# Kernel tuning notes

Hardware: AMD Instinct MI355X
Metric: run time of the kernel (lower is better)

## Reference

```python
"""Hybrid decoder layer: macaron half-step SwiGLU -> parallel head-group token mixing
(differential attention with ALiBi | stick-breaking attention) -> macaron half-step SwiGLU.
Every sub-layer uses sandwich RMSNorm and adaLN shift/scale/gate from a per-sequence vector c.

Inputs:  x (BATCH, SEQ, D_MODEL) float32, c (BATCH, D_MODEL) float32, per-layer parameters
         stacked over a leading DEPTH axis.
Output:  (BATCH, SEQ, D_MODEL)
"""
import jax, jax.numpy as jnp
from jax import lax
import numpy as np

D_MODEL = 1024
BATCH = 4
SEQ = 8192
DEPTH = 1

HEAD_DIM = 64
DIFF_HEADS = 4
DIFF_V_DIM = 2 * HEAD_DIM
SB_HEADS = 8
D_DIFF = DIFF_HEADS * DIFF_V_DIM
D_SB = SB_HEADS * HEAD_DIM
D_MIX = D_DIFF + D_SB
D_FF = 2816
BLOCK_Q = 128
N_MOD = 9
RMS_EPS = 1e-6
FFN_RES_WEIGHT = 0.5
MIX_RES_WEIGHT = 1.0


def rms_norm(x, gain):
    xf = x.astype(jnp.float32)
    y = xf * lax.rsqrt(jnp.mean(xf * xf, axis=-1, keepdims=True) + RMS_EPS)
    return (y * gain.astype(jnp.float32)).astype(x.dtype)


def swiglu(h, w_gate, w_up, w_down):
    return (jax.nn.silu(h @ w_gate) * (h @ w_up)) @ w_down


def sandwich(x, f, g_pre, g_post, shift, scale, gate, res_w):
    h = rms_norm(x, g_pre) * (1.0 + scale[:, None, :]) + shift[:, None, :]
    y = rms_norm(f(h), g_post)
    return x + res_w * gate[:, None, :] * y


def alibi_slopes(n):
    return 2.0 ** (-8.0 * jnp.arange(1, n + 1, dtype=jnp.float32) / n)


def hybrid_mixer(h, w_in, w_out, lam_q1, lam_k1, lam_q2, lam_k2, diff_subln, sb_beta, lambda_init):
    B, S, _ = h.shape
    nb = S // BLOCK_Q
    scale = 1.0 / np.sqrt(HEAD_DIM).astype(np.float32)
    proj = h @ w_in
    dq, dk, dv, sq, sk, sv = jnp.split(proj, 6, axis=-1)
    dq = dq.reshape(B, S, DIFF_HEADS, 2, HEAD_DIM)
    dk = dk.reshape(B, S, DIFF_HEADS, 2, HEAD_DIM)
    dv = dv.reshape(B, S, DIFF_HEADS, DIFF_V_DIM)
    sq = sq.reshape(B, S, SB_HEADS, HEAD_DIM)
    sk = sk.reshape(B, S, SB_HEADS, HEAD_DIM)
    sv = sv.reshape(B, S, SB_HEADS, HEAD_DIM)

    f32 = jnp.float32
    lam = (jnp.exp(jnp.sum(lam_q1.astype(f32) * lam_k1.astype(f32)))
           - jnp.exp(jnp.sum(lam_q2.astype(f32) * lam_k2.astype(f32))) + lambda_init)
    slopes = alibi_slopes(DIFF_HEADS)
    key_pos = jnp.arange(S)

    dq_blk = dq.reshape(B, nb, BLOCK_Q, DIFF_HEADS, 2, HEAD_DIM).transpose(1, 0, 2, 3, 4, 5)
    sq_blk = sq.reshape(B, nb, BLOCK_Q, SB_HEADS, HEAD_DIM).transpose(1, 0, 2, 3, 4)

    def block(args):
        i, q_d, q_s = args
        q_pos = i * BLOCK_Q + jnp.arange(BLOCK_Q)
        dist = q_pos[:, None] - key_pos[None, :]
        s_d = jnp.einsum('bqhcd,bkhcd->bhcqk', q_d, dk).astype(f32) * scale
        s_d = s_d - slopes[None, :, None, None, None] * dist.astype(f32)
        s_d = jnp.where(dist >= 0, s_d, -jnp.inf)
        p = jax.nn.softmax(s_d, axis=-1)
        w_diff = p[:, :, 0] - lam * p[:, :, 1]
        o_d = jnp.einsum('bhqk,bkhe->bqhe', w_diff.astype(dv.dtype), dv)
        z = jnp.einsum('bqhd,bkhd->bhqk', q_s, sk).astype(f32) * scale
        strict = dist > 0
        log_beta = jax.nn.log_sigmoid(z)
        log_1m = jnp.where(strict, jax.nn.log_sigmoid(-z), 0.0)
        suffix = lax.cumsum(log_1m, axis=3, reverse=True) - log_1m
        att = jnp.where(strict, jnp.exp(log_beta + suffix), 0.0)
        o_s = jnp.einsum('bhqk,bkhd->bqhd', att.astype(sv.dtype), sv)
        return o_d, o_s

    o_d, o_s = lax.map(block, (jnp.arange(nb), dq_blk, sq_blk))
    o_d = o_d.transpose(1, 0, 2, 3, 4).reshape(B, S, DIFF_HEADS, DIFF_V_DIM)
    o_s = o_s.transpose(1, 0, 2, 3, 4).reshape(B, S, D_SB)
    o_d = (rms_norm(o_d, diff_subln) * (1.0 - lambda_init)).reshape(B, S, D_DIFF)
    o_s = rms_norm(o_s, sb_beta)
    return jnp.concatenate([o_d, o_s], axis=-1) @ w_out


def setup_inputs(seed: int = 0) -> dict:
    key = jax.random.key(seed)
    ks = jax.random.split(key, 24)
    f32 = jnp.float32
    nrm = lambda k, shape, s: jax.random.normal(k, shape, f32) * s
    gain = lambda k, n: 1.0 + nrm(k, (DEPTH, n), 0.02)
    D = D_MODEL
    return {
        "x": nrm(ks[0], (BATCH, SEQ, D), 1.0),
        "c": nrm(ks[1], (BATCH, D), 1.0),
        "w_ada": nrm(ks[2], (DEPTH, D, N_MOD * D), 0.5 * D ** -0.5),
        "b_ada": nrm(ks[3], (DEPTH, N_MOD * D), 0.01),
        "ffn1_g_pre": gain(ks[4], D),
        "ffn1_g_post": gain(ks[5], D),
        "ffn1_w_gate": nrm(ks[6], (DEPTH, D, D_FF), D ** -0.5),
        "ffn1_w_up": nrm(ks[7], (DEPTH, D, D_FF), D ** -0.5),
        "ffn1_w_down": nrm(ks[8], (DEPTH, D_FF, D), D_FF ** -0.5),
        "mix_g_pre": gain(ks[9], D),
        "mix_g_post": gain(ks[10], D),
        "w_in": nrm(ks[11], (DEPTH, D, 3 * D_MIX), D ** -0.5),
        "w_out": nrm(ks[12], (DEPTH, D_MIX, D), D_MIX ** -0.5),
        "lam_q1": nrm(ks[13], (DEPTH, HEAD_DIM), 0.1),
        "lam_k1": nrm(ks[14], (DEPTH, HEAD_DIM), 0.1),
        "lam_q2": nrm(ks[15], (DEPTH, HEAD_DIM), 0.1),
        "lam_k2": nrm(ks[16], (DEPTH, HEAD_DIM), 0.1),
        "diff_subln": gain(ks[17], DIFF_V_DIM),
        "sb_beta": gain(ks[18], D_SB),
        "ffn2_g_pre": gain(ks[19], D),
        "ffn2_g_post": gain(ks[20], D),
        "ffn2_w_gate": nrm(ks[21], (DEPTH, D, D_FF), D ** -0.5),
        "ffn2_w_up": nrm(ks[22], (DEPTH, D, D_FF), D ** -0.5),
        "ffn2_w_down": nrm(ks[23], (DEPTH, D_FF, D), D_FF ** -0.5),
    }


def reference(x, c, w_ada, b_ada, ffn1_g_pre, ffn1_g_post, ffn1_w_gate, ffn1_w_up, ffn1_w_down,
              mix_g_pre, mix_g_post, w_in, w_out, lam_q1, lam_k1, lam_q2, lam_k2, diff_subln, sb_beta,
              ffn2_g_pre, ffn2_g_post, ffn2_w_gate, ffn2_w_up, ffn2_w_down):
    for l in range(DEPTH):
        lambda_init = 0.8 - 0.6 * float(np.exp(-0.3 * l))
        mod = jax.nn.silu(c) @ w_ada[l] + b_ada[l]
        (sh1, sc1, g1, sh2, sc2, g2, sh3, sc3, g3) = jnp.split(mod, N_MOD, axis=-1)
        x = sandwich(x, lambda h: swiglu(h, ffn1_w_gate[l], ffn1_w_up[l], ffn1_w_down[l]),
                     ffn1_g_pre[l], ffn1_g_post[l], sh1, sc1, g1, FFN_RES_WEIGHT)
        x = sandwich(x, lambda h: hybrid_mixer(h, w_in[l], w_out[l], lam_q1[l], lam_k1[l], lam_q2[l],
                                               lam_k2[l], diff_subln[l], sb_beta[l], lambda_init),
                     mix_g_pre[l], mix_g_post[l], sh2, sc2, g2, MIX_RES_WEIGHT)
        x = sandwich(x, lambda h: swiglu(h, ffn2_w_gate[l], ffn2_w_up[l], ffn2_w_down[l]),
                     ffn2_g_pre[l], ffn2_g_post[l], sh3, sc3, g3, FFN_RES_WEIGHT)
    return x
```

## Files before the change

kernel.hip:

```cpp
#include <hip/hip_runtime.h>
#include <hip/hip_cooperative_groups.h>
#include <cstdio>
#include <cstdint>
#include <cmath>
namespace cg = cooperative_groups;
namespace pg8 {
#define PG8_LAS __attribute__((address_space(3)))
typedef unsigned short bf16_t;
typedef short bf16x8 __attribute__((ext_vector_type(8)));
typedef float f32x4 __attribute__((ext_vector_type(4)));
typedef unsigned u32x4 __attribute__((ext_vector_type(4)));
constexpr int BM = 256, BK = 64, HALF = 128, HTB = HALF * BK * 2  , STAGE_BYTES = 8 * HTB, NXCD = 8, WGM = 8;

__host__ __device__ __forceinline__ int lds_byte(int r, int c) { const int st = (r >> 4) * 2 + (c >> 5), rr = r & 15, cc = c & 31, ob = rr * 64 + cc * 2; return st * 1024 + (ob ^ (((ob >> 9) & 1) << 5)); }
__host__ __device__ __forceinline__ void stage_rc(int b, int& R, int& C) { const int st = b / 1024, sb = b % 1024, swz = sb ^ (((sb >> 9) & 1) << 5); R = (st >> 1) * 16 + swz / 64; C = (st & 1) * 32 + (swz % 64) / 2; }
__host__ __device__ __forceinline__ int perm32(int rho) { const int n = rho >> 4, i = rho & 15; return 8 * (i >> 2) + 4 * n + (i & 3); }

struct Unit { int pm, pn; };
struct Gemm { const bf16_t* A; const bf16_t* Bt; int M, N, K; };

struct StaticOrder {
    int nM, nN, nwg, G, c, wgm, rev;
    __host__ __device__ void init(int M, int N, int G_, int c_, int wgm_ = WGM, int rev_ = 0) { nM = M / BM; nN = N / BM; nwg = nM * nN; G = G_; c = c_; wgm = wgm_; rev = rev_; }
    __host__ __device__ bool next(int i, Unit& u) const {
// ... 268 lines not shown
__device__ __forceinline__ unsigned cvtpk_c(float lo, float hi) { const f32x2 v = {lo, hi}; const bf16x2_t b = __builtin_convertvector(v, bf16x2_t); return __builtin_bit_cast(unsigned, b); }
__device__ __forceinline__ bf16x8 pack8(const f32x16& p, int b) {
    u32x4 w; w.x = cvtpk_c(p[b], p[b + 1]); w.y = cvtpk_c(p[b + 2], p[b + 3]); w.z = cvtpk_c(p[b + 4], p[b + 5]); w.w = cvtpk_c(p[b + 6], p[b + 7]);
    return __builtin_bit_cast(bf16x8, w);
}
#define MFMA32(a, b, c) __builtin_amdgcn_mfma_f32_32x32x16_bf16((a), (b), (c), 0, 0, 0)
__device__ __forceinline__ float max3f(float a, float b, float c) { float r; asm("v_max3_f32 %0, %1, %2, %3" : "=v"(r) : "v"(a), "v"(b), "v"(c)); return r; }
__device__ __forceinline__ float xhalf_max(float m) { auto rr = __builtin_amdgcn_permlane32_swap(__float_as_uint(m), __float_as_uint(m), false, false); return fmaxf(__uint_as_float(rr[0]), __uint_as_float(rr[1])); }
__device__ __forceinline__ float xhalf_sum(float m) { auto rr = __builtin_amdgcn_permlane32_swap(__float_as_uint(m), __float_as_uint(m), false, false); return __uint_as_float(rr[0]) + __uint_as_float(rr[1]); }

template <int MODE, int DV>
__device__ __forceinline__ void attn_unit(LAS unsigned char* lds, const bf16* __restrict__ QK, int qcol, int kcol, const bf16* __restrict__ Vt,
                                          size_t rowbase, int qb, float slope2, float kinfa, float kinfb, float* __restrict__ Of, bf16* __restrict__ Ob, int ocol) {
    constexpr int NDB = DV / 32, NVC = DV / 64, NACC = NDB;
    int tid_l = threadIdx.x; asm volatile("" : "+v"(tid_l));
    const int tid = tid_l, lane = tid & 63, r32 = lane & 31, hi = lane >> 5;
    const int wid = __builtin_amdgcn_readfirstlane(tid >> 6);
    const int q0 = qb * 256, tw0 = q0 + 32 * wid, t = tw0 + r32;
    const int NT = 4 * qb + 4;
    bf16x8 qf[4];
    { const bf16* qp = QK + (rowbase + t) * 2048 + qcol + hi * 8;
#pragma unroll
      for (int ds = 0; ds < 4; ++ds) qf[ds] = *(const GAS bf16x8*)(qp + ds * 16); }
    float rowc = 0.f;
    if (MODE == 0) {
        float sa = 0.f, sb2 = 0.f;
#pragma unroll
        for (int ds = 0; ds < 4; ++ds) { const u32x4 w = __builtin_bit_cast(u32x4, qf[ds]);
            const float e0 = __uint_as_float(w.x << 16), e1 = __uint_as_float(w.x & 0xffff0000u), e2 = __uint_as_float(w.y << 16), e3 = __uint_as_float(w.y & 0xffff0000u);
            const float e4 = __uint_as_float(w.z << 16), e5 = __uint_as_float(w.z & 0xffff0000u), e6 = __uint_as_float(w.w << 16), e7 = __uint_as_float(w.w & 0xffff0000u);
            const float q2 = (e0 * e0 + e1 * e1) + (e2 * e2 + e3 * e3) + (e4 * e4 + e5 * e5) + (e6 * e6 + e7 * e7);
            if (ds < 2) sa += q2; else sb2 += q2; }
        sa = xhalf_sum(sa); sb2 = xhalf_sum(sb2);
        rowc = (sqrtf(sa * kinfa) + sqrtf(sb2 * kinfb)) * 1.02f;
    }
    const int krow = tid >> 3, kch = tid & 7;
    const bf16* ksrc = QK + (rowbase + krow) * 2048 + kcol + kch * 8;
    const unsigned kdst = krow * KSTR + kch * 16;
    const bf16* vsrc = Vt + (size_t)krow * SEQ + kch * 8;
    const unsigned vdst = KBUFB + krow * KSTR + kch * 16;
    const unsigned koff = r32 * KSTR + hi * 16;
    LAS unsigned* flags = (LAS unsigned*)(lds + FLAG_OFF);

    f32x16 o[NACC];
#pragma unroll
    for (int d = 0; d < NACC; ++d)
#pragma unroll
        for (int r = 0; r < 16; ++r) o[d][r] = 0.f;
    float mrun = 0.f, carry = 0.f, lrun = 0.f;
    bool wdone = false, first = true;
    bf16x8 ut0, ut1, uone;
    { const u32x4 c = {0x3F803F80u, 0x3F803F80u, 0x3F803F80u, 0x3F803F80u}; uone = __builtin_bit_cast(bf16x8, c); }
    if (MODE == 1) {
        u32x4 a, b;
        unsigned e0[8], e1[8];
#pragma unroll
        for (int j = 0; j < 8; ++j) { const int jj = 8 * (j >> 2) + 4 * hi + (j & 3); e0[j] = (jj > r32) ? 0x3F80u : 0u; e1[j] = (16 + jj > r32) ? 0x3F80u : 0u; }
        a.x = e0[0] | (e0[1] << 16); a.y = e0[2] | (e0[3] << 16); a.z = e0[4] | (e0[5] << 16); a.w = e0[6] | (e0[7] << 16);
        b.x = e1[0] | (e1[1] << 16); b.y = e1[2] | (e1[3] << 16); b.z = e1[4] | (e1[5] << 16); b.w = e1[6] | (e1[7] << 16);
        ut0 = __builtin_bit_cast(bf16x8, a); ut1 = __builtin_bit_cast(bf16x8, b);
    }
    u32x4 kreg[2], vreg[2][NVC];
#define ATT_LOAD(set_, kt_) do { kreg[set_] = *(const GAS u32x4*)(ksrc + (size_t)(kt_) * 64 * 2048); \
        _Pragma("unroll") for (int i_ = 0; i_ < NVC; ++i_) vreg[set_][i_] = *(const GAS u32x4*)(vsrc + (size_t)i_ * 64 * SEQ + (kt_) * 64); } while (0)
#define ATT_STORE(set_, stg_) do { *(LAS u32x4*)(lds + (stg_) * STAGEB + kdst) = kreg[set_]; \
        _Pragma("unroll") for (int i_ = 0; i_ < NVC; ++i_) *(LAS u32x4*)(lds + (stg_) * STAGEB + vdst + i_ * 64 * KSTR) = vreg[set_][i_]; } while (0)
    ATT_LOAD(0, NT - 1); ATT_LOAD(1, (NT - 2 > 0) ? NT - 2 : 0); ATT_STORE(0, 0);
    __syncthreads();
    int kt = NT - 1; bool fin = false;
    for (;;) {
#pragma unroll
      for (int hh = 0; hh < 2; ++hh) {
        const bool hasn = (kt > 0);
        ATT_LOAD(hh, (kt - 2 > 0) ? kt - 2 : 0);
        const int k0 = kt * 64;
        const LAS unsigned char* sb = lds + hh * STAGEB;
        const bool active = ((MODE == 0) ? (k0 <= tw0 + 31) : (k0 < tw0 + 31)) && !wdone;
        if (active) {
            f32x16 p0, p1;
            if (MODE == 0) {
                const float bb = slope2 * (float)(k0 + 4 * hi - t) - mrun;
#pragma unroll
                for (int r = 0; r < 16; ++r) { const float c = __builtin_fmaf(slope2, (float)((r & 3) + 8 * (r >> 2)), bb); p0[r] = c; p1[r] = __builtin_fmaf(slope2, 32.0f, c); }
            } else {
#pragma unroll
                for (int r = 0; r < 16; ++r) { p0[r] = 0.f; p1[r] = 0.f; }
            }
#pragma unroll
            for (int ds = 0; ds < 4; ++ds) {
                const bf16x8 k0f = *(const LAS bf16x8*)(sb + koff + ds * 32);
                const bf16x8 k1f = *(const LAS bf16x8*)(sb + koff + 32 * KSTR + ds * 32);
                p0 = MFMA32(k0f, qf[ds], p0); p1 = MFMA32(k1f, qf[ds], p1);
            }
            const bool diag = (MODE == 0) ? (k0 + 63 > tw0) : (k0 + 63 >= tw0);
            bf16x8 pf0, pf1, pf2, pf3;
            if (MODE == 0) {
                if (diag) {
#pragma unroll
                    for (int r = 0; r < 16; ++r) { const int key = k0 + crow(r, hi); if (key > t) p0[r] = -INFINITY; if (key + 32 > t) p1[r] = -INFINITY; }
                }
                float mx;
                { float a0 = max3f(p0[0], p0[1], p0[2]), a1 = max3f(p0[3], p0[4], p0[5]), a2 = max3f(p0[6], p0[7], p0[8]), a3 = max3f(p0[9], p0[10], p0[11]);
                  float a4 = max3f(p0[12], p0[13], p0[14]), a5 = max3f(p0[15], p1[0], p1[1]), a6 = max3f(p1[2], p1[3], p1[4]), a7 = max3f(p1[5], p1[6], p1[7]);
                  float a8 = max3f(p1[8], p1[9], p1[10]), a9 = max3f(p1[11], p1[12], p1[13]), a10 = max3f(p1[14], p1[15], a0);
                  a1 = max3f(a1, a2, a3); a4 = max3f(a4, a5, a6); a7 = max3f(a7, a8, a9);
                  mx = xhalf_max(max3f(max3f(a1, a4, a7), a10, a10)); }
                if (first || __any(mx > 6.0f)) {
                    const float dl = first ? mx : fmaxf(mx, 0.f);
#pragma unroll
                    for (int r = 0; r < 16; ++r) { p0[r] -= dl; p1[r] -= dl; }
                    mrun += dl;
                    if (!first) { const float alpha = __builtin_amdgcn_exp2f(-dl); lrun *= alpha;
#pragma unroll
                        for (int d = 0; d < NACC; ++d)
#pragma unroll
                            for (int r = 0; r < 16; ++r) o[d][r] *= alpha; }
                    first = false;
                }
#pragma unroll
                for (int r = 0; r < 16; ++r) { p0[r] = __builtin_amdgcn_exp2f(p0[r]); p1[r] = __builtin_amdgcn_exp2f(p1[r]); }
                { float s0 = p0[0] + p1[0], s1 = p0[1] + p1[1], s2 = p0[2] + p1[2], s3 = p0[3] + p1[3];
#pragma unroll
                  for (int r = 4; r < 16; r += 4) { s0 += p0[r] + p1[r]; s1 += p0[r + 1] + p1[r + 1]; s2 += p0[r + 2] + p1[r + 2]; s3 += p0[r + 3] + p1[r + 3]; }
                  lrun += (s0 + s1) + (s2 + s3); }
                pf0 = pack8(p0, 0); pf1 = pack8(p0, 8); pf2 = pack8(p1, 0); pf3 = pack8(p1, 8);
                wdone = __all(rowc - slope2 * (float)(t - k0 + 1) < mrun - 32.0f) != 0;
            } else {
                float ts = 0.f;
                f32x16 l0, l1;
#pragma unroll
                for (int r = 0; r < 16; ++r) {
                    { const float z = p0[r]; const float e = __builtin_amdgcn_exp2f(-fabsf(z)); const float sp = fmaxf(-z, 0.f) + __builtin_amdgcn_logf(1.0f + e);
                      const float lb = -sp; float lm = lb - z; if (diag && !(k0 + crow(r, hi) < t)) lm = 0.f; l0[r] = lm; ts += lm; p0[r] = lb + carry; }
                    { const float z = p1[r]; const float e = __builtin_amdgcn_exp2f(-fabsf(z)); const float sp = fmaxf(-z, 0.f) + __builtin_amdgcn_logf(1.0f + e);
                      const float lb = -sp; float lm = lb - z; if (diag && !(k0 + 32 + crow(r, hi) < t)) lm = 0.f; l1[r] = lm; ts += lm; p1[r] = lb + carry; }
                }
                const bf16x8 L0a = pack8(l0, 0), L0b = pack8(l0, 8), L1a = pack8(l1, 0), L1b = pack8(l1, 8);
                p0 = MFMA32(ut0, L0a, p0); p0 = MFMA32(ut1, L0b, p0); p0 = MFMA32(uone, L1a, p0); p0 = MFMA32(uone, L1b, p0);
                p1 = MFMA32(ut0, L1a, p1); p1 = MFMA32(ut1, L1b, p1);
#pragma unroll
                for (int r = 0; r < 16; ++r) {
                    float a0 = __builtin_amdgcn_exp2f(p0[r]), a1 = __builtin_amdgcn_exp2f(p1[r]);
                    if (diag) { if (!(k0 + crow(r, hi) < t)) a0 = 0.f; if (!(k0 + 32 + crow(r, hi) < t)) a1 = 0.f; }
                    p0[r] = a0; p1[r] = a1;
                }
                ts = xhalf_sum(ts);
                carry += ts;
                pf0 = pack8(p0, 0); pf1 = pack8(p0, 8); pf2 = pack8(p1, 0); pf3 = pack8(p1, 8);
                wdone = __all(carry < THR) != 0;
            }
#pragma unroll
            for (int d = 0; d < NDB; ++d) {
                const LAS unsigned char* vb = sb + KBUFB + d * 32 * KSTR + koff;
                const bf16x8 v0 = *(const LAS bf16x8*)(vb), v1 = *(const LAS bf16x8*)(vb + 32), v2 = *(const LAS bf16x8*)(vb + 64), v3 = *(const LAS bf16x8*)(vb + 96);
                o[d] = MFMA32(v0, pf0, o[d]); o[d] = MFMA32(v1, pf1, o[d]); o[d] = MFMA32(v2, pf2, o[d]); o[d] = MFMA32(v3, pf3, o[d]);
            }
        }
        if (hasn) ATT_STORE(hh ^ 1, hh ^ 1);
        if (lane == 0) flags[hh * 8 + wid] = wdone ? 1u : 0u;
        __syncthreads();
        if (!hasn) { fin = true; break; }
        { const unsigned f = flags[hh * 8 + (lane & 7)]; if (__all(f != 0u)) { fin = true; break; } }
        --kt;
      }
      if (fin) break;
    }
#undef ATT_LOAD
#undef ATT_STORE
    if (MODE == 0) {
        const float inv = 1.0f / xhalf_sum(lrun);
        bf16* op = (bf16*)Of + (rowbase + t) * 1024 + ocol + 4 * hi;
#pragma unroll
        for (int d = 0; d < NDB; ++d)
#pragma unroll
            for (int g = 0; g < 4; ++g) { u32x2 w; w.x = pk_bf16(o[d][4 * g] * inv, o[d][4 * g + 1] * inv); w.y = pk_bf16(o[d][4 * g + 2] * inv, o[d][4 * g + 3] * inv); *(GAS u32x2*)(op + 32 * d + 8 * g) = w; }
    } else {
        bf16* op = Ob + (rowbase + t) * 512 + ocol + 4 * hi;
#pragma unroll
        for (int d = 0; d < NDB; ++d)
#pragma unroll
            for (int g = 0; g < 4; ++g) { u32x2 w; w.x = pk_bf16(o[d][4 * g], o[d][4 * g + 1]); w.y = pk_bf16(o[d][4 * g + 2], o[d][4 * g + 3]); *(GAS u32x2*)(op + 32 * d + 8 * g) = w; }
    }
}
#undef MFMA32
}

#define XB_TMO      128
#define XB_XCNT(j)  (256  + 64 * (j))
#define XB_XSUB(j)  (1280 + 64 * (j))
#define XB_XGEN(j)  (2304 + 64 * (j))
#define XB_TOP      3328
#define XB_TOPGEN   3392
#define XCD_BAR_WORDS 3456
#define XB_SPIN_CAP (1u << 18)

__device__ __forceinline__ unsigned xb_ld(unsigned* p)              { return __hip_atomic_load(p, __ATOMIC_RELAXED, __HIP_MEMORY_SCOPE_AGENT); }
__device__ __forceinline__ unsigned xb_add(unsigned* p, unsigned v) { return __hip_atomic_fetch_add(p, v, __ATOMIC_RELAXED, __HIP_MEMORY_SCOPE_AGENT); }
__device__ __forceinline__ unsigned xb_xcc_id() { return (unsigned)__builtin_amdgcn_s_getreg((3 << 11) | 20) & 0xFu; }
#define XB_SPIN(cond, bar) do { unsigned _sp = 0; while (cond) { __builtin_amdgcn_s_sleep(1); \
    if ((++_sp & 255u) == 0u) { if (xb_ld(&(bar)[XB_TMO])) break; if (_sp > XB_SPIN_CAP) { atomicAdd(&(bar)[XB_TMO], 1u); break; } } } } while (0)

struct XcdBarrier {
    unsigned* bar; unsigned x;
    volatile LAS unsigned* st;
};

__device__ __forceinline__ XcdBarrier xcd_barrier_post(unsigned* bar, volatile LAS unsigned* st) {
    XcdBarrier b; b.bar = bar; b.x = xb_xcc_id(); b.st = st;
    if (threadIdx.x == 0) (void)xb_add(&bar[XB_XCNT(b.x)], 1u);
    return b;
}
__device__ __forceinline__ void xcd_barrier_complete(unsigned* bar, unsigned x, unsigned& nloc, unsigned& nx) {
    const unsigned G = gridDim.x * gridDim.y * gridDim.z;
    unsigned sum, cnt, mine, sp = 0u;
    for (;;) {
        sum = 0u; cnt = 0u; mine = 0u;
#pragma unroll
        for (unsigned j = 0; j < 16; ++j) { const unsigned c = xb_ld(&bar[XB_XCNT(j)]); sum += c; cnt += (c > 0u) ? 1u : 0u; mine = (j == x) ? c : mine; }
        if (sum == G) break;
        __builtin_amdgcn_s_sleep(1);
        if ((++sp & 255u) == 0u) { if (xb_ld(&bar[XB_TMO])) break; if (sp > XB_SPIN_CAP) { atomicAdd(&bar[XB_TMO], 1u); break; } }
    }
    nloc = mine > 0u ? mine : 1u; nx = cnt > 0u ? cnt : 1u;
}

__device__ __forceinline__ void xcd_barrier(const XcdBarrier& b) {
    asm volatile("s_waitcnt vmcnt(0)" ::: "memory");
    __syncthreads();
    if (threadIdx.x == 0) {
        unsigned* bar = b.bar;
        __builtin_amdgcn_s_waitcnt(0);
        unsigned nloc = b.st[0], nx = b.st[1];
        if (nloc == 0u) { xcd_barrier_complete(bar, b.x, nloc, nx); b.st[0] = nloc; b.st[1] = nx; }
        const unsigned old = xb_add(&bar[XB_XSUB(b.x)], 1u);
        const unsigned gen = old / nloc;
        if (old + 1u == (gen + 1u) * nloc) {
            __builtin_amdgcn_fence(__ATOMIC_RELEASE, "agent");
            asm volatile("s_waitcnt vmcnt(0)" ::: "memory");
            const unsigned og = xb_add(&bar[XB_TOP], 1u);
            const unsigned tg = og / nx;
            if (og + 1u == (tg + 1u) * nx) xb_add(&bar[XB_TOPGEN], 1u);
            else XB_SPIN(xb_ld(&bar[XB_TOPGEN]) == tg, bar);
            __builtin_amdgcn_fence(__ATOMIC_ACQUIRE, "agent");
            xb_add(&bar[XB_XGEN(b.x)], 1u);
            asm volatile("s_waitcnt vmcnt(0)" ::: "memory");
        } else {
            XB_SPIN(xb_ld(&bar[XB_XGEN(b.x)]) == gen, bar);
            __builtin_amdgcn_fence(__ATOMIC_ACQUIRE, "agent");
            asm volatile("s_waitcnt vmcnt(0)" ::: "memory");
        }
    }
    __syncthreads();
}

#ifndef WGM_GU
#define WGM_GU 4
#endif
#ifndef WGM_N1K
#define WGM_N1K 4
#endif
#ifndef WGM_IN
#define WGM_IN 4
#endif
#ifndef PHASE_MASK
#define PHASE_MASK 0xFFFF
#endif
#define PH(n) (((PHASE_MASK) >> (n)) & 1)
#ifndef DUP_MASK
#define DUP_MASK 0
#endif
#ifndef ATT_DUP
#define ATT_DUP 0
#endif
#define REP(n) for (int rep_ = 0; rep_ < 1 + (((DUP_MASK) >> (n)) & 1); ++rep_)
#ifndef ATT_PASS_MASK
#define ATT_PASS_MASK 3
#endif
struct Args { const float* in[24]; float* out; unsigned char* ws; };

__device__ __forceinline__ void transpose_item(const float* __restrict__ W, int K, int N, bf16* __restrict__ WT, int mode, LAS float* scr, int item, int lane) {
    const int nblk = N / 32, kb = item / nblk, nb = item % nblk, k0 = 64 * kb, n0 = 32 * nb;
#pragma unroll
    for (int i = 0; i < 8; ++i) { const int kk = 8 * i + (lane >> 3), nq = 4 * (lane & 7);
        const f32x4 v = __builtin_nontemporal_load((const GAS f32x4*)(W + (size_t)(k0 + kk) * N + n0 + nq)); LAS float* d = scr + kk * 33 + nq; d[0] = v.x; d[1] = v.y; d[2] = v.z; d[3] = v.w; }
    asm volatile("s_waitcnt lgkmcnt(0)" ::: "memory");
    const int c = lane & 7;
#pragma unroll
    for (int j = 0; j < 4; ++j) { const int n = (lane >> 3) + 8 * j; const LAS float* s = scr + (8 * c) * 33 + n;
        u32x4 o; o.x = pk_bf16(s[0 * 33], s[1 * 33]); o.y = pk_bf16(s[2 * 33], s[3 * 33]); o.z = pk_bf16(s[4 * 33], s[5 * 33]); o.w = pk_bf16(s[6 * 33], s[7 * 33]);
        const int ng = n0 + n; const int nr = (mode == 0) ? ng : (256 * (ng >> 7) + (ng & 127) + (mode == 2 ? 128 : 0));
        *(GAS u32x4*)(WT + (size_t)nr * K + k0 + 8 * c) = o; }
    asm volatile("s_waitcnt lgkmcnt(0)" ::: "memory");
}

template <bool HAS_F, bool HAS_H, bool XIN_B = false, bool XOUT_B = false>
__device__ __forceinline__ void rowpass(const void* xin_, const bf16* __restrict__ Fb, void* xout_, bf16* __restrict__ H,
                                        const float* __restrict__ gpost, const float* __restrict__ modp, int gi  , float resw,
                                        const float* __restrict__ gpre, int sci, int shi, int gw, int lane) {
    constexpr int RPW = M / 2048;
    const int row_lo = gw * RPW; const int b = row_lo / SEQ;
    const float* mb = modp + (size_t)b * (NMOD * DM);
    f32x4 Cg[4], A[4], Sh[4];
#pragma unroll
    for (int j = 0; j < 4; ++j) { const int col = 256 * j + 4 * lane;
        if (HAS_F) { const f32x4 g = *(const GAS f32x4*)(mb + gi * DM + col), gp = *(const GAS f32x4*)(gpost + col); Cg[j] = g * gp * resw; }
        if (HAS_H) { const f32x4 s = *(const GAS f32x4*)(mb + sci * DM + col), gp = *(const GAS f32x4*)(gpre + col); A[j] = gp * (s + 1.0f); Sh[j] = *(const GAS f32x4*)(mb + shi * DM + col); } }
// ... 33 lines not shown
                *(GAS u32x2*)(H + (size_t)row * DM + 256 * j + 4 * lane) = w; }
        }
    }
}
#undef RP_LDX

__device__ __forceinline__ void rowpass_attn(const float* __restrict__ Od, const bf16* __restrict__ Os, bf16* __restrict__ H, const float* __restrict__ subln,
                                             const float* __restrict__ sbeta, float lam, int gw, int lane) {
    constexpr int RPW = M / 2048;
    const int hd = lane >> 4, e0 = 8 * (lane & 15);
    const f32x4 sl0 = *(const GAS f32x4*)(subln + e0), sl1 = *(const GAS f32x4*)(subln + e0 + 4);
    const f32x4 be0 = *(const GAS f32x4*)(sbeta + 8 * lane), be1 = *(const GAS f32x4*)(sbeta + 8 * lane + 4);
#define RA_UNPK(W_, V_) do { V_[0] = __uint_as_float(W_.x << 16); V_[1] = __uint_as_float(W_.x & 0xffff0000u); V_[2] = __uint_as_float(W_.y << 16); V_[3] = __uint_as_float(W_.y & 0xffff0000u); \
        V_[4] = __uint_as_float(W_.z << 16); V_[5] = __uint_as_float(W_.z & 0xffff0000u); V_[6] = __uint_as_float(W_.w << 16); V_[7] = __uint_as_float(W_.w & 0xffff0000u); } while (0)
    const int row_lo = gw * RPW;
    u32x4 n0 = __builtin_nontemporal_load((const GAS u32x4*)((const bf16*)Od + (size_t)row_lo * 1024 + hd * 256 + e0)), n1 = __builtin_nontemporal_load((const GAS u32x4*)((const bf16*)Od + (size_t)row_lo * 1024 + hd * 256 + 128 + e0));
    u32x4 ns = __builtin_nontemporal_load((const GAS u32x4*)(Os + (size_t)row_lo * 512 + 8 * lane));
    for (int row = row_lo; row < row_lo + RPW; ++row) {
        const u32x4 w0 = n0, w1 = n1, ws = ns;
        { const int rn = (row + 1 < row_lo + RPW) ? row + 1 : row;
          n0 = __builtin_nontemporal_load((const GAS u32x4*)((const bf16*)Od + (size_t)rn * 1024 + hd * 256 + e0)); n1 = __builtin_nontemporal_load((const GAS u32x4*)((const bf16*)Od + (size_t)rn * 1024 + hd * 256 + 128 + e0));
          ns = __builtin_nontemporal_load((const GAS u32x4*)(Os + (size_t)rn * 512 + 8 * lane)); }
        float a0[8], a1[8], v[8], sv[8];
        RA_UNPK(w0, a0); RA_UNPK(w1, a1); RA_UNPK(ws, sv);
        float ss = 0.f, s2 = 0.f;
#pragma unroll
        for (int i = 0; i < 8; ++i) { v[i] = a0[i] - a1[i] * lam; ss += v[i] * v[i]; s2 += sv[i] * sv[i]; }
        ss = row16_sum(ss);
        const float rstd = 0.8f / sqrtf(ss * (1.0f / 128.0f) + RMS_EPS);
        u32x4 od; od.x = pk_bf16(v[0] * rstd * sl0.x, v[1] * rstd * sl0.y); od.y = pk_bf16(v[2] * rstd * sl0.z, v[3] * rstd * sl0.w);
        od.z = pk_bf16(v[4] * rstd * sl1.x, v[5] * rstd * sl1.y); od.w = pk_bf16(v[6] * rstd * sl1.z, v[7] * rstd * sl1.w);
        *(GAS u32x4*)(H + (size_t)row * 1024 + hd * 128 + e0) = od;
        const float rstd2 = 1.0f / sqrtf(wave_sum(s2) * (1.0f / 512.0f) + RMS_EPS);
        u32x4 o; o.x = pk_bf16(sv[0] * rstd2 * be0.x, sv[1] * rstd2 * be0.y); o.y = pk_bf16(sv[2] * rstd2 * be0.z, sv[3] * rstd2 * be0.w);
        o.z = pk_bf16(sv[4] * rstd2 * be1.x, sv[5] * rstd2 * be1.y); o.w = pk_bf16(sv[6] * rstd2 * be1.z, sv[7] * rstd2 * be1.w);
        *(GAS u32x4*)(H + (size_t)row * 1024 + 512 + 8 * lane) = o;
    }
#undef RA_UNPK
}

#define KAS __attribute__((address_space(4)))
__device__ __forceinline__ const float* karg(int i) { const KAS char* ka = (const KAS char*)__builtin_amdgcn_kernarg_segment_ptr(); return (const float*)(*(const volatile KAS unsigned long long*)(ka + 8 * i)); }
#define AIN(i) karg(i)
__device__ __forceinline__ int fresh_tid() { int t = threadIdx.x; asm volatile("" : "+v"(t)); return t; }
__global__ void __launch_bounds__(512) fwd_megakernel(Args args) {
    extern __shared__ __attribute__((aligned(16))) unsigned char lds_raw[];
    cg::grid_group grid = cg::this_grid();
    LAS unsigned char* lds = (LAS unsigned char*)lds_raw;
    const int wave = __builtin_amdgcn_readfirstlane((int)threadIdx.x >> 6);
#define tid (fresh_tid())
#define lane (fresh_tid() & 63)
    const int G = gridDim.x, bx = blockIdx.x;
    const int vcu = (G % 8 == 0) ? (bx % 8) * (G / 8) + bx / 8 : bx;
    const int gw = vcu * 8 + wave, NGW = G * 8;
    unsigned* ctlw = (unsigned*)((unsigned char*)karg(25) + WS_CTLW);
    volatile LAS unsigned* MISC = (volatile LAS unsigned*)(lds + GEMM_LDS);
    if (tid < 64) MISC[tid] = 0u;
    __syncthreads();
    XcdBarrier bar = xcd_barrier_post(ctlw, MISC + 8);
#define WSP(off) ((unsigned char*)karg(25) + (off))
#define ctl ((float*)WSP(WS_CTL))
#define modp (((float*)WSP(WS_CTL)) + 1024)
#define out ((float*)karg(24))
#define Wgu1 ((bf16*)WSP(WS_WGU1))
#define Wd1 ((bf16*)WSP(WS_WD1))
#define Win ((bf16*)WSP(WS_WIN))
#define Wout ((bf16*)WSP(WS_WOUT))
#define Wgu2 ((bf16*)WSP(WS_WGU2))
#define Wd2 ((bf16*)WSP(WS_WD2))
#define H ((bf16*)WSP(WS_H))
#define F ((float*)WSP(WS_F))
#define ACT ((bf16*)WSP(WS_ACT))
#define QK ((bf16*)WSP(WS_ACT))
#define VtD ((bf16*)WSP(WS_VTD))
#define VtS ((bf16*)WSP(WS_VTS))
#define Osb ((bf16*)WSP(WS_OSB))
#define XB ((bf16*)WSP(WS_XB))
    if (PH(0)) REP(0) {
        if (bx < 144) {
            LAS float* sc = (LAS float*)lds;
            LAS float* red = sc + 4096;
            const float* c = AIN(1);
            for (int i = tid; i < 4096; i += 512) { const float v = c[i]; sc[i] = v / (1.0f + __expf(-v)); }
            __syncthreads();
            const int col = bx * 64 + (tid & 63), kg = tid >> 6;
            const float* wp = AIN(2) + (size_t)(kg * 128) * (NMOD * DM) + col;
            float a0 = 0.f, a1 = 0.f, a2 = 0.f, a3 = 0.f;
#pragma unroll 8
            for (int k = 0; k < 128; ++k) { const float w = __builtin_nontemporal_load((const GAS float*)wp + (size_t)k * (NMOD * DM)); const int kk = kg * 128 + k;
                a0 += sc[kk] * w; a1 += sc[1024 + kk] * w; a2 += sc[2048 + kk] * w; a3 += sc[3072 + kk] * w; }
            red[(kg * 4 + 0) * 64 + (tid & 63)] = a0; red[(kg * 4 + 1) * 64 + (tid & 63)] = a1; red[(kg * 4 + 2) * 64 + (tid & 63)] = a2; red[(kg * 4 + 3) * 64 + (tid & 63)] = a3;
            __syncthreads();
            if (tid < 256) { const int b = tid >> 6, cc = tid & 63; float s = 0.f;
#pragma unroll
                for (int g = 0; g < 8; ++g) s += red[(g * 4 + b) * 64 + cc];
                modp[(size_t)b * (NMOD * DM) + bx * 64 + cc] = s + AIN(3)[bx * 64 + cc]; }
            __syncthreads();
        }
        if (bx == G - 1 && wave == 0) {
            const float s1 = wave_sum(AIN(13)[lane] * AIN(14)[lane]), s2 = wave_sum(AIN(15)[lane] * AIN(16)[lane]);
            if (lane == 0) ctl[0] = __expf(s1) - __expf(s2) + 0.2f;
        }
        LAS float* scr = (LAS float*)(lds + wave * 16384);
        constexpr int I_G = (DM / 64) * (DFF / 32), I_D = (DFF / 64) * (DM / 32), I_IN = (DM / 64) * (3 * DM / 32), I_OUT = (DM / 64) * (DM / 32);
        static_assert(I_G == I_D, "item counts");
        constexpr int NEARLY = 3 * I_G + I_IN;
        for (int itx = gw; itx < NEARLY; itx += NGW) {
            int r = itx;
            if (r < I_G) { transpose_item(AIN(6), DM, DFF, Wgu1, 1, scr, r, lane); continue; } r -= I_G;
            if (r < I_G) { transpose_item(AIN(7), DM, DFF, Wgu1, 2, scr, r, lane); continue; } r -= I_G;
            if (r < I_D) { transpose_item(AIN(8), DFF, DM, Wd1, 0, scr, r, lane); continue; } r -= I_D;
            transpose_item(AIN(11), DM, 3 * DM, Win, 0, scr, r, lane);
        }
    }
    if (G == 0x7ffffff0) grid.sync();
    xcd_barrier(bar);
#ifdef EXTRA_SYNCS
    for (int es = 0; es < EXTRA_SYNCS; ++es) xcd_barrier(bar);
#endif
    if (PH(1)) REP(1) rowpass<false, true>(AIN(0), nullptr, nullptr, H, nullptr, modp, 0, 0.f, AIN(4), 1, 0, gw, lane);
    xcd_barrier(bar);
    if (PH(2)) REP(2) { pg8::Gemm g{H, Wgu1, M, 2 * DFF, DM}; pg8::StaticOrder S; S.init(M, 2 * DFF, G, bx, WGM_GU); pg8::EpiSwiglu E{ACT, DFF};
      pg8::gemm_phase<pg8::EpiSwiglu, pg8::StaticOrder, true, true>(lds, g, S, E); }
    xcd_barrier(bar);
    if (PH(3)) REP(3) { pg8::Gemm g{ACT, Wd1, M, DM, DFF}; pg8::StaticOrder S; S.init(M, DM, G, bx, WGM_N1K, 1); pg8::EpiBf16Out E{(bf16*)F, DM};
      pg8::gemm_phase<pg8::EpiBf16Out, pg8::StaticOrder, true, true>(lds, g, S, E); }
    xcd_barrier(bar);
    if (PH(4)) REP(4) rowpass<true, true, false, true>(AIN(0), (const bf16*)F, XB, H, AIN(5), modp, 2, 0.5f, AIN(9), 4, 3, gw, lane);
    xcd_barrier(bar);
    if (PH(5)) REP(5) { pg8::Gemm g{H, Win, M, 3 * DM, DM}; pg8::StaticOrder S; S.init(M, 3 * DM, G, bx, WGM_IN); pg8::EpiProj E{QK, VtD, VtS, C2, SEQ, ctlw + CW_KINF};
      pg8::gemm_phase<pg8::EpiProj, pg8::StaticOrder, true, true>(lds, g, S, E); }
    xcd_barrier(bar);
    if (PH(6)) {
        const unsigned* kinfw = ctlw + CW_KINF;
        LAS unsigned* uslot = (LAS unsigned*)(lds + att::FLAG_OFF + 128);
        const unsigned myx = xb_xcc_id() & 7u;
        for (int qi = 0; qi < 8; ++qi) {
            const unsigned xq = (myx + (unsigned)qi) & 7u;
            unsigned* qctr = ctlw + CW_QUEUE + 64 * xq;
            for (;;) {
                if (tid == 0) *uslot = atomicAdd(qctr, 1u);
                __syncthreads();
                const unsigned u = *uslot;
                __syncthreads();
                if (u >= 128u) break;
                const int h = 3 - (int)(u >> 5), qb = 31 - (int)(u & 31), b = (int)(xq >> 1), vh = 2 * h + (int)(xq & 1);
                const float slope2 = 1.4426950408889634f * exp2f(-2.0f * (float)(h + 1));
                const float kinfa = __uint_as_float(kinfw[(b * 8 + vh) * 2]), kinfb = __uint_as_float(kinfw[(b * 8 + vh) * 2 + 1]);
                att::attn_unit<0, 128>(lds, QK, vh * 64, 512 + vh * 64, VtD + ((size_t)(b * 512 + h * 128)) * SEQ, (size_t)b * SEQ, qb, slope2, kinfa, kinfb, F, nullptr, vh * 128);
            }
        }
        {
            unsigned* qctr = ctlw + CW_QUEUE + 64 * 8;
            for (;;) {
                if (tid == 0) *uslot = atomicAdd(qctr, 1u);
                __syncthreads();
                const unsigned u = *uslot;
                __syncthreads();
                if (u >= 1024u) break;
                const int v = (int)u, qb = 31 - (v >> 5), b = (v & 31) >> 3, h = v & 7;
                att::attn_unit<1, 64>(lds, QK, 1024 + h * 64, 1536 + h * 64, VtS + ((size_t)(b * 512 + h * 64)) * SEQ, (size_t)b * SEQ, qb, 0.f, 0.f, 0.f, nullptr, Osb, h * 64);
            }
        }
        {
            constexpr int I_G2 = (DM / 64) * (DFF / 32), I_OUT2 = (DM / 64) * (DM / 32), NLATE = 3 * I_G2 + I_OUT2;
            unsigned* tq = ctlw + CW_QUEUE + 64 * 9;
            volatile LAS unsigned* tslot = MISC + 32;
            LAS float* scr = (LAS float*)(lds + wave * 16384);
            for (;;) {
                if (tid == 0) tslot[0] = atomicAdd(tq, 1u);
                __syncthreads();
                const unsigned ch = tslot[0];
                __syncthreads();
                if (ch * 8u >= (unsigned)NLATE) break;
                int r = (int)ch * 8 + wave;
                if (r < NLATE) {
                    if (r < I_OUT2) transpose_item(AIN(12), DM, DM, Wout, 0, scr, r, lane);
                    else { r -= I_OUT2;
                        if (r < I_G2) transpose_item(AIN(21), DM, DFF, Wgu2, 1, scr, r, lane);
                        else if (r < 2 * I_G2) transpose_item(AIN(22), DM, DFF, Wgu2, 2, scr, r - I_G2, lane);
                        else transpose_item(AIN(23), DFF, DM, Wd2, 0, scr, r - 2 * I_G2, lane); }
                }
            }
        }
    }
    xcd_barrier(bar);
    if (PH(7)) REP(7) rowpass_attn(F, Osb, H, AIN(17), AIN(18), ctl[0], gw, lane);
    xcd_barrier(bar);
    if (PH(8)) REP(8) { pg8::Gemm g{H, Wout, M, DM, DM}; pg8::StaticOrder S; S.init(M, DM, G, bx, WGM_N1K); pg8::EpiBf16Out E{(bf16*)F, DM};
      pg8::gemm_phase<pg8::EpiBf16Out, pg8::StaticOrder, true, true>(lds, g, S, E); }
    xcd_barrier(bar);
    if (PH(9)) REP(9) rowpass<true, true, true, true>(XB, (const bf16*)F, XB, H, AIN(10), modp, 5, 1.0f, AIN(19), 7, 6, gw, lane);
    xcd_barrier(bar);
    if (PH(10)) REP(10) { pg8::Gemm g{H, Wgu2, M, 2 * DFF, DM}; pg8::StaticOrder S; S.init(M, 2 * DFF, G, bx, WGM_GU); pg8::EpiSwiglu E{ACT, DFF};
      pg8::gemm_phase<pg8::EpiSwiglu, pg8::StaticOrder, true, true>(lds, g, S, E); }
    xcd_barrier(bar);
    if (PH(11)) REP(11) { pg8::Gemm g{ACT, Wd2, M, DM, DFF}; pg8::StaticOrder S; S.init(M, DM, G, bx, WGM_N1K, 1); pg8::EpiBf16Out E{(bf16*)F, DM};
      pg8::gemm_phase<pg8::EpiBf16Out, pg8::StaticOrder, true, true>(lds, g, S, E); }
    xcd_barrier(bar);
    if (PH(12)) REP(12) rowpass<true, false, true, false>(XB, (const bf16*)F, out, nullptr, AIN(20), modp, 8, 0.5f, nullptr, 0, 0, gw, lane);
}
#undef ctl
#undef modp
#undef out
#undef Wgu1
#undef Wd1
#undef Win
#undef Wout
#undef Wgu2
#undef Wd2
#undef H
#undef F
#undef ACT
#undef QK
#undef VtD
#undef VtS
#undef Osb
#undef XB

#undef tid
#undef lane
extern "C" void kernel_launch(void* const* d_in, const int* in_sizes, int n_in, void* d_out, int out_size, void* d_ws, size_t ws_size, hipStream_t stream) {
    static int grid = 0;
    if (grid == 0) {
        if (n_in != 24 || out_size != M * DM || ws_size < WS_END) { fprintf(stderr, "kernel_launch: unexpected shapes (n_in %d out %d ws %zu)\n", n_in, out_size, ws_size); grid = -1; return; }
        int dev = 0, cus = 0, per_cu = 0;
        hipGetDevice(&dev); hipDeviceGetAttribute(&cus, hipDeviceAttributeMultiprocessorCount, dev);
        if (hipFuncSetAttribute((const void*)fwd_megakernel, hipFuncAttributeMaxDynamicSharedMemorySize, LDS_BYTES) != hipSuccess) { fprintf(stderr, "kernel_launch: hipFuncSetAttribute failed\n"); grid = -1; return; }
        if (hipOccupancyMaxActiveBlocksPerMultiprocessor(&per_cu, (const void*)fwd_megakernel, 512, LDS_BYTES) != hipSuccess || per_cu < 1) { fprintf(stderr, "kernel_launch: occupancy query says %d blocks per CU\n", per_cu); per_cu = 1; }
        (void)hipGetLastError();
        if (cus < 256) { fprintf(stderr, "kernel_launch: built for a 256-CU device (got %d CUs)\n", cus); grid = -1; return; }
        grid = 256;
    }
    if (grid < 0) return;
    if (hipMemsetAsync((char*)d_ws + WS_CTLW, 0, CTLW_BYTES, stream) != hipSuccess) { fprintf(stderr, "kernel_launch: memset of the control words failed\n"); return; }
    Args a{};
    for (int i = 0; i < 24; ++i) a.in[i] = (const float*)d_in[i];
    a.out = (float*)d_out; a.ws = (unsigned char*)d_ws;
    void* kargs[] = {&a};
    hipError_t e = hipLaunchCooperativeKernel((const void*)fwd_megakernel, dim3(grid), dim3(512), kargs, LDS_BYTES, stream);
    if (e != hipSuccess) fprintf(stderr, "cooperative launch failed: %s (grid %d)\n", hipGetErrorString(e), grid);
}
```

Before: 1.631 ms.

## Restructure stick-breaking attention units to process head pairs per 128-query block

Adds a new sb_unit2 routine where each workgroup's 8 waves are split into two halves, each handling one of a pair of stick-breaking heads over a 128-row query block with 64-key tiles. K and V for both heads are staged together in LDS with a double-buffered stage layout. The unit queue is remapped from 1024 (qb of 32, batch, head) units to 1024 (qb of 64, batch, head-pair) units. The aim is to give each workgroup more concurrent work and finer query granularity for load balance, at the cost of more LDS per stage and a separate flag slot.

```diff
diff --git a/kernel.hip b/kernel.hip
--- a/kernel.hip
+++ b/kernel.hip
@@ -444,6 +444,182 @@
 #pragma unroll
             for (int d = 0; d < NDB; ++d) {
                 const LAS unsigned char* vb = sb + KBUFB + d * 32 * KSTR + koff;
+                const bf16x8 v0 = *(const LAS bf16x8*)(vb), v1 = *(const LAS bf16x8*)(vb + 32), v2 = *(const LAS bf16x8*)(vb + 64), v3 = *(const LAS bf16x8*)(vb + 96);
+                o[d] = MFMA32(v0, pf0, o[d]); o[d] = MFMA32(v1, pf1, o[d]); o[d] = MFMA32(v2, pf2, o[d]); o[d] = MFMA32(v3, pf3, o[d]);
+            }
+        }
+        if (hasn) ATT_STORE(hh ^ 1, hh ^ 1);
+        if (lane == 0) flags[hh * 8 + wid] = wdone ? 1u : 0u;
+        __syncthreads();
+        if (!hasn) { fin = true; break; }
+        { const unsigned f = flags[hh * 8 + (lane & 7)]; if (__all(f != 0u)) { fin = true; break; } }
+        --kt;
+      }
+      if (fin) break;
+    }
+#undef ATT_LOAD
+#undef ATT_STORE
+    if (MODE == 0) {
+        const float inv = 1.0f / xhalf_sum(lrun);
+        bf16* op = (bf16*)Of + (rowbase + t) * 1024 + ocol + 4 * hi;
+#pragma unroll
+        for (int d = 0; d < NDB; ++d)
+#pragma unroll
+            for (int g = 0; g < 4; ++g) { u32x2 w; w.x = pk_bf16(o[d][4 * g] * inv, o[d][4 * g + 1] * inv); w.y = pk_bf16(o[d][4 * g + 2] * inv, o[d][4 * g + 3] * inv); *(GAS u32x2*)(op + 32 * d + 8 * g) = w; }
+    } else {
+        bf16* op = Ob + (rowbase + t) * 512 + ocol + 4 * hi;
+#pragma unroll
+        for (int d = 0; d < NDB; ++d)
+#pragma unroll
+            for (int g = 0; g < 4; ++g) { u32x2 w; w.x = pk_bf16(o[d][4 * g], o[d][4 * g + 1]); w.y = pk_bf16(o[d][4 * g + 2], o[d][4 * g + 3]); *(GAS u32x2*)(op + 32 * d + 8 * g) = w; }
+    }
+}
+constexpr int SB2_KB = 64 * KSTR, SB2_STAGE = 4 * SB2_KB;
+template <int MODE, int DV>
+__device__ __forceinline__ void sb_unit2(LAS unsigned char* lds, const bf16* __restrict__ QK, int qcol, int kcol, const bf16* __restrict__ Vt, LAS unsigned* flags_,
+                                          size_t rowbase, int qb, float slope2, float kinfa, float kinfb, float* __restrict__ Of, bf16* __restrict__ Ob, int ocol) {
+    constexpr int NDB = DV / 32, NVC = DV / 64, NACC = NDB;
+    int tid_l = threadIdx.x; asm volatile("" : "+v"(tid_l));
+    const int tid = tid_l, lane = tid & 63, r32 = lane & 31, hi = lane >> 5;
+    const int wid = __builtin_amdgcn_readfirstlane(tid >> 6);
+    const int hsel = wid >> 2;
+    qcol += 64 * hsel; ocol += 64 * hsel;
+    const int q0 = qb * 128, tw0 = q0 + 32 * (wid & 3), t = tw0 + r32;
+    const int NT = 2 * qb + 2;
+    bf16x8 qf[4];
+    { const bf16* qp = QK + (rowbase + t) * 2048 + qcol + hi * 8;
+#pragma unroll
+      for (int ds = 0; ds < 4; ++ds) qf[ds] = *(const GAS bf16x8*)(qp + ds * 16); }
+    float rowc = 0.f;
+    if (MODE == 0) {
+        float sa = 0.f, sb2 = 0.f;
+#pragma unroll
+        for (int ds = 0; ds < 4; ++ds) { const u32x4 w = __builtin_bit_cast(u32x4, qf[ds]);
+            const float e0 = __uint_as_float(w.x << 16), e1 = __uint_as_float(w.x & 0xffff0000u), e2 = __uint_as_float(w.y << 16), e3 = __uint_as_float(w.y & 0xffff0000u);
+            const float e4 = __uint_as_float(w.z << 16), e5 = __uint_as_float(w.z & 0xffff0000u), e6 = __uint_as_float(w.w << 16), e7 = __uint_as_float(w.w & 0xffff0000u);
+            const float q2 = (e0 * e0 + e1 * e1) + (e2 * e2 + e3 * e3) + (e4 * e4 + e5 * e5) + (e6 * e6 + e7 * e7);
+            if (ds < 2) sa += q2; else sb2 += q2; }
+        sa = xhalf_sum(sa); sb2 = xhalf_sum(sb2);
+        rowc = (sqrtf(sa * kinfa) + sqrtf(sb2 * kinfb)) * 1.02f;
+    }
+    const int th = tid >> 8, idx = tid & 255, krow = idx >> 3, kch = idx & 7;
+    const bf16* ksrc = QK + (rowbase + krow) * 2048 + kcol + 64 * th + kch * 8;
+    const unsigned kdst = th * SB2_KB + krow * KSTR + kch * 16;
+    const bf16* vsrc = Vt + (size_t)(64 * th + krow) * SEQ + kch * 8;
+    const unsigned vdst = 2 * SB2_KB + th * SB2_KB + krow * KSTR + kch * 16;
+    const unsigned koff = hsel * SB2_KB + r32 * KSTR + hi * 16;
+    LAS unsigned* flags = flags_;
+
+    f32x16 o[NACC];
+#pragma unroll
+    for (int d = 0; d < NACC; ++d)
+#pragma unroll
+        for (int r = 0; r < 16; ++r) o[d][r] = 0.f;
+    float mrun = 0.f, carry = 0.f, lrun = 0.f;
+    bool wdone = false, first = true;
+    bf16x8 ut0, ut1, uone;
+    { const u32x4 c = {0x3F803F80u, 0x3F803F80u, 0x3F803F80u, 0x3F803F80u}; uone = __builtin_bit_cast(bf16x8, c); }
+    if (MODE == 1) {
+        u32x4 a, b;
+        unsigned e0[8], e1[8];
+#pragma unroll
+        for (int j = 0; j < 8; ++j) { const int jj = 8 * (j >> 2) + 4 * hi + (j & 3); e0[j] = (jj > r32) ? 0x3F80u : 0u; e1[j] = (16 + jj > r32) ? 0x3F80u : 0u; }
+        a.x = e0[0] | (e0[1] << 16); a.y = e0[2] | (e0[3] << 16); a.z = e0[4] | (e0[5] << 16); a.w = e0[6] | (e0[7] << 16);
+        b.x = e1[0] | (e1[1] << 16); b.y = e1[2] | (e1[3] << 16); b.z = e1[4] | (e1[5] << 16); b.w = e1[6] | (e1[7] << 16);
+        ut0 = __builtin_bit_cast(bf16x8, a); ut1 = __builtin_bit_cast(bf16x8, b);
+    }
+    u32x4 kreg[2][2], vreg[2][2];
+#define ATT_LOAD(set_, kt_) do { _Pragma("unroll") for (int i_ = 0; i_ < 2; ++i_) { kreg[set_][i_] = *(const GAS u32x4*)(ksrc + ((size_t)(kt_) * 64 + 32 * i_) * 2048); \
+        vreg[set_][i_] = *(const GAS u32x4*)(vsrc + (size_t)i_ * 32 * SEQ + (kt_) * 64); } } while (0)
+#define ATT_STORE(set_, stg_) do { _Pragma("unroll") for (int i_ = 0; i_ < 2; ++i_) { *(LAS u32x4*)(lds + (stg_) * SB2_STAGE + kdst + i_ * 32 * KSTR) = kreg[set_][i_]; \
+        *(LAS u32x4*)(lds + (stg_) * SB2_STAGE + vdst + i_ * 32 * KSTR) = vreg[set_][i_]; } } while (0)
+    ATT_LOAD(0, NT - 1); ATT_LOAD(1, (NT - 2 > 0) ? NT - 2 : 0); ATT_STORE(0, 0);
+    __syncthreads();
+    int kt = NT - 1; bool fin = false;
+    for (;;) {
+#pragma unroll
+      for (int hh = 0; hh < 2; ++hh) {
+        const bool hasn = (kt > 0);
+        ATT_LOAD(hh, (kt - 2 > 0) ? kt - 2 : 0);
+        const int k0 = kt * 64;
+        const LAS unsigned char* sb = lds + hh * SB2_STAGE;
+        const bool active = ((MODE == 0) ? (k0 <= tw0 + 31) : (k0 < tw0 + 31)) && !wdone;
+        if (active) {
+            f32x16 p0, p1;
+            if (MODE == 0) {
+                const float bb = slope2 * (float)(k0 + 4 * hi - t) - mrun;
+#pragma unroll
+                for (int r = 0; r < 16; ++r) { const float c = __builtin_fmaf(slope2, (float)((r & 3) + 8 * (r >> 2)), bb); p0[r] = c; p1[r] = __builtin_fmaf(slope2, 32.0f, c); }
+            } else {
+#pragma unroll
+                for (int r = 0; r < 16; ++r) { p0[r] = 0.f; p1[r] = 0.f; }
+            }
+#pragma unroll
+            for (int ds = 0; ds < 4; ++ds) {
+                const bf16x8 k0f = *(const LAS bf16x8*)(sb + koff + ds * 32);
+                const bf16x8 k1f = *(const LAS bf16x8*)(sb + koff + 32 * KSTR + ds * 32);
+                p0 = MFMA32(k0f, qf[ds], p0); p1 = MFMA32(k1f, qf[ds], p1);
+            }
+            const bool diag = (MODE == 0) ? (k0 + 63 > tw0) : (k0 + 63 >= tw0);
+            bf16x8 pf0, pf1, pf2, pf3;
+            if (MODE == 0) {
+                if (diag) {
+#pragma unroll
+                    for (int r = 0; r < 16; ++r) { const int key = k0 + crow(r, hi); if (key > t) p0[r] = -INFINITY; if (key + 32 > t) p1[r] = -INFINITY; }
+                }
+                float mx;
+                { float a0 = max3f(p0[0], p0[1], p0[2]), a1 = max3f(p0[3], p0[4], p0[5]), a2 = max3f(p0[6], p0[7], p0[8]), a3 = max3f(p0[9], p0[10], p0[11]);
+                  float a4 = max3f(p0[12], p0[13], p0[14]), a5 = max3f(p0[15], p1[0], p1[1]), a6 = max3f(p1[2], p1[3], p1[4]), a7 = max3f(p1[5], p1[6], p1[7]);
+                  float a8 = max3f(p1[8], p1[9], p1[10]), a9 = max3f(p1[11], p1[12], p1[13]), a10 = max3f(p1[14], p1[15], a0);
+                  a1 = max3f(a1, a2, a3); a4 = max3f(a4, a5, a6); a7 = max3f(a7, a8, a9);
+                  mx = xhalf_max(max3f(max3f(a1, a4, a7), a10, a10)); }
+                if (first || __any(mx > 6.0f)) {
+                    const float dl = first ? mx : fmaxf(mx, 0.f);
+#pragma unroll
+                    for (int r = 0; r < 16; ++r) { p0[r] -= dl; p1[r] -= dl; }
+                    mrun += dl;
+                    if (!first) { const float alpha = __builtin_amdgcn_exp2f(-dl); lrun *= alpha;
+#pragma unroll
+                        for (int d = 0; d < NACC; ++d)
+#pragma unroll
+                            for (int r = 0; r < 16; ++r) o[d][r] *= alpha; }
+                    first = false;
+                }
+#pragma unroll
+                for (int r = 0; r < 16; ++r) { p0[r] = __builtin_amdgcn_exp2f(p0[r]); p1[r] = __builtin_amdgcn_exp2f(p1[r]); }
+                { float s0 = p0[0] + p1[0], s1 = p0[1] + p1[1], s2 = p0[2] + p1[2], s3 = p0[3] + p1[3];
+#pragma unroll
+                  for (int r = 4; r < 16; r += 4) { s0 += p0[r] + p1[r]; s1 += p0[r + 1] + p1[r + 1]; s2 += p0[r + 2] + p1[r + 2]; s3 += p0[r + 3] + p1[r + 3]; }
+                  lrun += (s0 + s1) + (s2 + s3); }
+                pf0 = pack8(p0, 0); pf1 = pack8(p0, 8); pf2 = pack8(p1, 0); pf3 = pack8(p1, 8);
+                wdone = __all(rowc - slope2 * (float)(t - k0 + 1) < mrun - 32.0f) != 0;
+            } else {
+                float ts = 0.f;
+                f32x16 l0, l1;
+#pragma unroll
+                for (int r = 0; r < 16; ++r) {
+                    { const float z = p0[r]; const float e = __builtin_amdgcn_exp2f(-fabsf(z)); const float sp = fmaxf(-z, 0.f) + __builtin_amdgcn_logf(1.0f + e);
+                      const float lb = -sp; float lm = lb - z; if (diag && !(k0 + crow(r, hi) < t)) lm = 0.f; l0[r] = lm; ts += lm; p0[r] = lb + carry; }
+                    { const float z = p1[r]; const float e = __builtin_amdgcn_exp2f(-fabsf(z)); const float sp = fmaxf(-z, 0.f) + __builtin_amdgcn_logf(1.0f + e);
+                      const float lb = -sp; float lm = lb - z; if (diag && !(k0 + 32 + crow(r, hi) < t)) lm = 0.f; l1[r] = lm; ts += lm; p1[r] = lb + carry; }
+                }
+                const bf16x8 L0a = pack8(l0, 0), L0b = pack8(l0, 8), L1a = pack8(l1, 0), L1b = pack8(l1, 8);
+                p0 = MFMA32(ut0, L0a, p0); p0 = MFMA32(ut1, L0b, p0); p0 = MFMA32(uone, L1a, p0); p0 = MFMA32(uone, L1b, p0);
+                p1 = MFMA32(ut0, L1a, p1); p1 = MFMA32(ut1, L1b, p1);
+#pragma unroll
+                for (int r = 0; r < 16; ++r) {
+                    float a0 = __builtin_amdgcn_exp2f(p0[r]), a1 = __builtin_amdgcn_exp2f(p1[r]);
+                    if (diag) { if (!(k0 + crow(r, hi) < t)) a0 = 0.f; if (!(k0 + 32 + crow(r, hi) < t)) a1 = 0.f; }
+                    p0[r] = a0; p1[r] = a1;
+                }
+                ts = xhalf_sum(ts);
+                carry += ts;
+                pf0 = pack8(p0, 0); pf1 = pack8(p0, 8); pf2 = pack8(p1, 0); pf3 = pack8(p1, 8);
+                wdone = __all(carry < THR) != 0;
+            }
+#pragma unroll
+            for (int d = 0; d < NDB; ++d) {
+                const LAS unsigned char* vb = sb + 2 * SB2_KB + d * 32 * KSTR + koff;
                 const bf16x8 v0 = *(const LAS bf16x8*)(vb), v1 = *(const LAS bf16x8*)(vb + 32), v2 = *(const LAS bf16x8*)(vb + 64), v3 = *(const LAS bf16x8*)(vb + 96);
                 o[d] = MFMA32(v0, pf0, o[d]); o[d] = MFMA32(v1, pf1, o[d]); o[d] = MFMA32(v2, pf2, o[d]); o[d] = MFMA32(v3, pf3, o[d]);
             }
@@ -783,14 +959,15 @@
         }
         {
             unsigned* qctr = ctlw + CW_QUEUE + 64 * 8;
+            volatile LAS unsigned* sslot = MISC + 40; LAS unsigned* sflags = (LAS unsigned*)(lds + GEMM_LDS) + 44;
             for (;;) {
-                if (tid == 0) *uslot = atomicAdd(qctr, 1u);
+                if (tid == 0) sslot[0] = atomicAdd(qctr, 1u);
                 __syncthreads();
-                const unsigned u = *uslot;
+                const unsigned u = sslot[0];
                 __syncthreads();
                 if (u >= 1024u) break;
-                const int v = (int)u, qb = 31 - (v >> 5), b = (v & 31) >> 3, h = v & 7;
-                att::attn_unit<1, 64>(lds, QK, 1024 + h * 64, 1536 + h * 64, VtS + ((size_t)(b * 512 + h * 64)) * SEQ, (size_t)b * SEQ, qb, 0.f, 0.f, 0.f, nullptr, Osb, h * 64);
+                const int v = (int)u, qb = 63 - (v >> 4), b = (v & 15) >> 2, hp = v & 3;
+                att::sb_unit2<1, 64>(lds, QK, 1024 + hp * 128, 1536 + hp * 128, VtS + ((size_t)(b * 512 + hp * 128)) * SEQ, sflags, (size_t)b * SEQ, qb, 0.f, 0.f, 0.f, nullptr, Osb, hp * 128);
             }
         }
         {
```

After: 1.628 ms. Within noise of the previous version (-0.2%).
